# Kernel optimization log

Hardware: AMD Instinct MI355X
Metric: run time of the kernel (lower is better)

## Reference

```python
"""Two layers of a hybrid autoregressive decoder trunk with sandwich RMSNorm.

Layer 0 (even): one combined input projection feeds two parallel head groups,
  A = differential softmax attention (NoPE, causal) and
  B = chunkwise-parallel mLSTM matrix memory (exp input gate, sigmoid forget gate,
      running-max stabiliser, short causal conv on q/k).
  Each branch output is multiplied by its own SiLU gate path; outputs are
  concatenated and mapped by one output projection.
Layer 1 (odd): C = chunked gMLP spatial gating (128-position chunks, lower-triangular
  128x128 mixing matrix per channel group), multiplied by a SiLU gate path.
Every layer: x <- x + RMSNorm_post(mixer(RMSNorm_pre(x))).

Input  x: (BATCH, SEQ, D_MODEL) float32.  Output: (BATCH, SEQ, D_MODEL).
"""
import math
import jax, jax.numpy as jnp
from jax import lax

D_MODEL = 1024
BATCH = 8
SEQ = 4096
DEPTH = 2

EPS = 1e-6
DA_HEADS = 8
DA_QK_DIM = 64
DA_V_DIM = 2 * DA_QK_DIM
DA_WIDTH = DA_HEADS * DA_V_DIM
Q_BLOCK = 128
ML_HEADS = 4
ML_QK_DIM = 128
ML_V_DIM = 256
ML_WIDTH = ML_HEADS * ML_V_DIM
ML_CHUNK = 128
CONV_WIDTH = 4
SG_GROUPS = 8
SG_CHUNK = 128
SG_WIDTH = 2 * D_MODEL
SG_GROUP_DIM = SG_WIDTH // SG_GROUPS

EVEN_SIZES = (
    DA_HEADS * 2 * DA_QK_DIM,
    DA_HEADS * 2 * DA_QK_DIM,
    DA_WIDTH,
    DA_WIDTH,
    2 * ML_HEADS * ML_QK_DIM,
    ML_WIDTH,
    ML_HEADS,
    ML_HEADS,
    ML_WIDTH,
    ML_WIDTH,
)
EVEN_IN = sum(EVEN_SIZES)
ODD_SIZES = (SG_WIDTH, SG_WIDTH, SG_WIDTH)
ODD_IN = sum(ODD_SIZES)


def _split(t, sizes):
    out, off = [], 0
    for n in sizes:
        out.append(t[..., off:off + n])
        off += n
    return out


def rmsnorm(x, g):
    xf = x.astype(jnp.float32)
    y = xf * lax.rsqrt(jnp.mean(xf * xf, axis=-1, keepdims=True) + EPS)
    return (y * g.astype(jnp.float32)).astype(x.dtype)


def causal_dwconv(x, w, b):
    S = x.shape[1]
    xp = jnp.pad(x, ((0, 0), (CONV_WIDTH - 1, 0), (0, 0)))
    return sum(w[j] * xp[:, j:j + S] for j in range(CONV_WIDTH)) + b


def diff_attention(q, k, v, lam):
    B, S = q.shape[:2]
    nb = S // Q_BLOCK
    qb = (q * DA_QK_DIM ** -0.5).reshape(B, nb, Q_BLOCK, DA_HEADS, 2, DA_QK_DIM)
    qb = qb.transpose(1, 0, 3, 4, 2, 5)
    kt = k.transpose(0, 2, 3, 1, 4)
    vt = v.transpose(0, 2, 1, 3)
    k_pos = jnp.arange(S)

    def block(args):
        qi, i = args
        s = jnp.einsum('bhcqd,bhckd->bhcqk', qi, kt).astype(jnp.float32)
        q_pos = i * Q_BLOCK + jnp.arange(Q_BLOCK)
        s = jnp.where(k_pos[None, :] <= q_pos[:, None], s, -jnp.inf)
        p = jax.nn.softmax(s, axis=-1)
        a = p[:, :, 0] - lam * p[:, :, 1]
        return jnp.einsum('bhqk,bhkv->bhqv', a.astype(vt.dtype), vt)

    o = lax.map(block, (qb, jnp.arange(nb)))
    return o.transpose(1, 0, 3, 2, 4).reshape(B, S, DA_HEADS, DA_V_DIM)


def mlstm_chunkwise(q, k, v, i_pre, f_pre):
    B, S, H, dk = q.shape
    dv = v.shape[-1]
    L = ML_CHUNK
    nc = S // L
    f32 = jnp.float32

    def chunks(t):
        t = t.astype(f32).reshape(B, nc, L, H, *t.shape[3:])
        return jnp.moveaxis(t, 3, 1)

    qc = chunks(q) * dk ** -0.5
    kc = chunks(k)
    vc = chunks(v)
    ic = chunks(i_pre)
    lf = jax.nn.log_sigmoid(chunks(f_pre))
    bcum = jnp.cumsum(lf, axis=-1)
    b_last = bcum[..., -1]
    g = b_last[..., None] - bcum + ic

    def step(carry, inp):
        C, n, m = carry
        bl, gs, ks, vs = inp
        m_new = jnp.maximum(bl + m, jnp.max(gs, axis=-1))
        decay = jnp.exp(bl + m - m_new)
        w = jnp.exp(gs - m_new[..., None])
        C_new = decay[..., None, None] * C + jnp.einsum('bhl,bhlk,bhlv->bhkv', w, ks, vs)
        n_new = decay[..., None] * n + jnp.einsum('bhl,bhlk->bhk', w, ks)
        return (C_new, n_new, m_new), (C, n, m)

    init = (jnp.zeros((B, H, dk, dv), f32), jnp.zeros((B, H, dk), f32), jnp.zeros((B, H), f32))
    xs = (jnp.moveaxis(b_last, 2, 0), jnp.moveaxis(g, 2, 0),
          jnp.moveaxis(kc, 2, 0), jnp.moveaxis(vc, 2, 0))
    _, (C_prev, n_prev, m_prev) = lax.scan(step, init, xs)
    C_prev = jnp.moveaxis(C_prev, 0, 2)
    n_prev = jnp.moveaxis(n_prev, 0, 2)
    m_prev = jnp.moveaxis(m_prev, 0, 2)

    causal = jnp.tril(jnp.ones((L, L), dtype=bool))
    log_d = bcum[..., :, None] - bcum[..., None, :] + ic[..., None, :]
    log_d = jnp.where(causal, log_d, -jnp.inf)
    log_inter = bcum + m_prev[..., None]
    m_t = jnp.maximum(log_inter, jnp.max(log_d, axis=-1))
    dmat = jnp.exp(log_d - m_t[..., None])
    inter_w = jnp.exp(log_inter - m_t)
    qk = jnp.einsum('bhctd,bhcsd->bhcts', qc, kc) * dmat
    num = (jnp.einsum('bhcts,bhcsv->bhctv', qk, vc)
           + inter_w[..., None] * jnp.einsum('bhctd,bhcdv->bhctv', qc, C_prev))
    den = jnp.sum(qk, axis=-1) + inter_w * jnp.einsum('bhctd,bhcd->bhct', qc, n_prev)
    h = num / jnp.maximum(jnp.abs(den), jnp.exp(-m_t))[..., None]
    h = jnp.moveaxis(h, 1, 3).reshape(B, S, H, dv)
    return h.astype(q.dtype)


def even_mixer(h, layer, w_in, b_igate, b_fgate, conv_w, conv_b,
               lambda_q1, lambda_k1, lambda_q2, lambda_k2, da_head_g, ml_head_g, w_out):
    B, S, _ = h.shape
    p = jnp.einsum('bsd,de->bse', h, w_in)
    da_q, da_k, da_v, da_z, ml_qk, ml_v, ml_i, ml_f, ml_o, ml_z = _split(p, EVEN_SIZES)

    f32 = jnp.float32
    lam_init = 0.8 - 0.6 * math.exp(-0.3 * layer)
    lam = (jnp.exp(jnp.dot(lambda_q1.astype(f32), lambda_k1.astype(f32)))
           - jnp.exp(jnp.dot(lambda_q2.astype(f32), lambda_k2.astype(f32))) + lam_init)
    o_a = diff_attention(da_q.reshape(B, S, DA_HEADS, 2, DA_QK_DIM),
                         da_k.reshape(B, S, DA_HEADS, 2, DA_QK_DIM),
                         da_v.reshape(B, S, DA_HEADS, DA_V_DIM), lam)
    o_a = rmsnorm(o_a, da_head_g) * (1.0 - lam_init)
    y_a = o_a.reshape(B, S, DA_WIDTH) * jax.nn.silu(da_z)

    qk = jax.nn.silu(causal_dwconv(ml_qk, conv_w, conv_b))
    ml_q, ml_k = _split(qk, (ML_HEADS * ML_QK_DIM, ML_HEADS * ML_QK_DIM))
    hm = mlstm_chunkwise(ml_q.reshape(B, S, ML_HEADS, ML_QK_DIM),
                         ml_k.reshape(B, S, ML_HEADS, ML_QK_DIM),
                         ml_v.reshape(B, S, ML_HEADS, ML_V_DIM),
                         ml_i + b_igate, ml_f + b_fgate)
    hm = hm * jax.nn.sigmoid(ml_o).reshape(B, S, ML_HEADS, ML_V_DIM)
    hm = rmsnorm(hm, ml_head_g)
    y_b = hm.reshape(B, S, ML_WIDTH) * jax.nn.silu(ml_z)

    y = jnp.concatenate([y_a, y_b], axis=-1)
    return jnp.einsum('bse,ed->bsd', y, w_out)


def odd_mixer(h, sg_norm_g, w_in, w_spatial, b_spatial, w_out):
    B, S, _ = h.shape
    nc = S // SG_CHUNK
    p = jnp.einsum('bsd,de->bse', h, w_in)
    u, v, z = _split(p, ODD_SIZES)
    u = jax.nn.gelu(u)
    v = rmsnorm(jax.nn.gelu(v), sg_norm_g)
    vg = v.reshape(B, nc, SG_CHUNK, SG_GROUPS, SG_GROUP_DIM)
    causal = jnp.tril(jnp.ones((SG_CHUNK, SG_CHUNK), dtype=w_spatial.dtype))
    wm = w_spatial * causal
    vs = jnp.einsum('gts,bcsgd->bctgd', wm, vg) + b_spatial.T[None, None, :, :, None]
    y = u * vs.reshape(B, S, SG_WIDTH) * jax.nn.silu(z)
    return jnp.einsum('bse,ed->bsd', y, w_out)


def setup_inputs(seed: int = 0) -> dict:
    key = jax.random.key(seed)
    ks = jax.random.split(key, 24)
    f32 = jnp.float32

    def nrm(k, shape, scale):
        return jax.random.normal(k, shape, f32) * scale

    def gain(k, n):
        return 1.0 + 0.05 * jax.random.normal(k, (n,), f32)

    return {
        "x": nrm(ks[0], (BATCH, SEQ, D_MODEL), 1.0),
        "l0_pre_g": gain(ks[1], D_MODEL),
        "l0_w_in": nrm(ks[2], (D_MODEL, EVEN_IN), D_MODEL ** -0.5),
        "l0_b_igate": nrm(ks[3], (ML_HEADS,), 0.1),
        "l0_b_fgate": 3.0 + nrm(ks[4], (ML_HEADS,), 0.5),
        "l0_conv_w": nrm(ks[5], (CONV_WIDTH, 2 * ML_HEADS * ML_QK_DIM), CONV_WIDTH ** -0.5),
        "l0_conv_b": nrm(ks[6], (2 * ML_HEADS * ML_QK_DIM,), 0.02),
        "l0_lambda_q1": nrm(ks[7], (DA_QK_DIM,), 0.1),
        "l0_lambda_k1": nrm(ks[8], (DA_QK_DIM,), 0.1),
        "l0_lambda_q2": nrm(ks[9], (DA_QK_DIM,), 0.1),
        "l0_lambda_k2": nrm(ks[10], (DA_QK_DIM,), 0.1),
        "l0_da_head_g": gain(ks[11], DA_V_DIM),
        "l0_ml_head_g": gain(ks[12], ML_V_DIM),
        "l0_w_out": nrm(ks[13], (DA_WIDTH + ML_WIDTH, D_MODEL), (DA_WIDTH + ML_WIDTH) ** -0.5),
        "l0_post_g": gain(ks[14], D_MODEL),
        "l1_pre_g": gain(ks[15], D_MODEL),
        "l1_w_in": nrm(ks[16], (D_MODEL, ODD_IN), D_MODEL ** -0.5),
        "l1_sg_norm_g": gain(ks[17], SG_WIDTH),
        "l1_w_spatial": nrm(ks[18], (SG_GROUPS, SG_CHUNK, SG_CHUNK), SG_CHUNK ** -0.5),
        "l1_b_spatial": 1.0 + nrm(ks[19], (SG_GROUPS, SG_CHUNK), 0.1),
        "l1_w_out": nrm(ks[20], (SG_WIDTH, D_MODEL), SG_WIDTH ** -0.5),
        "l1_post_g": gain(ks[21], D_MODEL),
    }


def reference(x, l0_pre_g, l0_w_in, l0_b_igate, l0_b_fgate, l0_conv_w, l0_conv_b,
              l0_lambda_q1, l0_lambda_k1, l0_lambda_q2, l0_lambda_k2, l0_da_head_g,
              l0_ml_head_g, l0_w_out, l0_post_g,
              l1_pre_g, l1_w_in, l1_sg_norm_g, l1_w_spatial, l1_b_spatial, l1_w_out, l1_post_g):
    layers = [
        (l0_pre_g, l0_post_g, (l0_w_in, l0_b_igate, l0_b_fgate, l0_conv_w, l0_conv_b,
                               l0_lambda_q1, l0_lambda_k1, l0_lambda_q2, l0_lambda_k2,
                               l0_da_head_g, l0_ml_head_g, l0_w_out)),
        (l1_pre_g, l1_post_g, (l1_sg_norm_g, l1_w_in, l1_w_spatial, l1_b_spatial, l1_w_out)),
    ]
    h = x
    for l in range(DEPTH):
        pre_g, post_g, params = layers[l]
        hn = rmsnorm(h, pre_g)
        if l % 2 == 0:
            y = even_mixer(hn, l, *params)
        else:
            y = odd_mixer(hn, *params)
        h = h + rmsnorm(y, post_g)
    return h
```

## Files before the change

### kernel.hip

```cpp
#include <hip/hip_runtime.h>
#include <hip/hip_cooperative_groups.h>
#include <cstdio>
#include <cstdint>
namespace cg = cooperative_groups;
__device__ __forceinline__ int fresh_tid() { int t = (int)threadIdx.x; asm volatile("" : "+v"(t)); return t; }
namespace pg8 {
#define PG8_LAS __attribute__((address_space(3)))
typedef unsigned short bf16_t;
typedef short bf16x8 __attribute__((ext_vector_type(8)));
typedef float f32x4 __attribute__((ext_vector_type(4)));
typedef unsigned u32x4 __attribute__((ext_vector_type(4)));
constexpr int BM = 256, BK = 64, HALF = 128, HTB = HALF * BK * 2  , STAGE_BYTES = 8 * HTB, NXCD = 8, WGM = 8;

__host__ __device__ __forceinline__ int lds_byte(int r, int c) { const int st = (r >> 4) * 2 + (c >> 5), rr = r & 15, cc = c & 31, ob = rr * 64 + cc * 2; return st * 1024 + (ob ^ (((ob >> 9) & 1) << 5)); }
__host__ __device__ __forceinline__ void stage_rc(int b, int& R, int& C) { const int st = b / 1024, sb = b % 1024, swz = sb ^ (((sb >> 9) & 1) << 5); R = (st >> 1) * 16 + swz / 64; C = (st & 1) * 32 + (swz % 64) / 2; }
__host__ __device__ __forceinline__ int perm32(int rho) { const int n = rho >> 4, i = rho & 15; return 8 * (i >> 2) + 4 * n + (i & 3); }

struct Unit { int pm, pn; };
struct Gemm { const bf16_t* A; const bf16_t* Bt; int M, N, K, lda, ldb; };

struct StaticOrder {
    int nM, nN, nwg, G, c;
    __host__ __device__ void init(int M, int N, int G_, int c_) { nM = M / BM; nN = N / BM; nwg = nM * nN; G = G_; c = c_; }
    __host__ __device__ bool next(int i, Unit& u) const {
// ... 438 lines not shown
  for(;t+5<NT;t+=2){
    STEP(pB0,pB1,pA0,pA1,t,true,true,true);     WAIT_BAR(2); RESC(); ROT();
    STEP(pA0,pA1,pB0,pB1,t+1,true,true,true);   WAIT_BAR(2); RESC(); ROT();
  }
  #undef CMASK
  #define CMASK(P0,P1,t) do{int jb_=(t)-(NT-4); if(jb_>=0)cmask(P0,P1,jb_,qrel,hi);}while(0)
  #define ENDW(tt) do{ if((tt)+3<NT){WAIT_BAR(2);} else if((tt)+2<NT){WAIT_BAR(1);} else {WAIT_BAR(0);} }while(0)
  for(;t+1<NT;t+=2){
    STEP(pB0,pB1,pA0,pA1,t,(t+3<NT),(t+1<NT),(t+1<NT));       ENDW(t);   RESC(); ROT();
    STEP(pA0,pA1,pB0,pB1,t+1,(t+4<NT),(t+2<NT),(t+2<NT));     ENDW(t+1); RESC(); ROT();
  }
  STEP(pB0,pB1,pA0,pA1,NT-1,false,false,false); RESC();
  { float sacc=pB0[0]+pB0[1]; _Pragma("unroll") for(int r=2;r<16;++r)sacc+=pB0[r]; _Pragma("unroll") for(int r=0;r<16;++r)sacc+=pB1[r]; l_reg+=sacc;
    pw0=(u32x4){PKW(pB0,0),PKW(pB0,2),PKW(pB0,4),PKW(pB0,6)};pw1=(u32x4){PKW(pB0,8),PKW(pB0,10),PKW(pB0,12),PKW(pB0,14)};pw2=(u32x4){PKW(pB1,0),PKW(pB1,2),PKW(pB1,4),PKW(pB1,6)};pw3=(u32x4){PKW(pB1,8),PKW(pB1,10),PKW(pB1,12),PKW(pB1,14)};
    SBAR(); pv(o,vb0+sl_cur,PAF(0),PAF(1),PAF(2),PAF(3)); }
  #undef PKW
  #undef PAF
  #undef VFR
  #undef PIN
  #undef MX3
  #undef GAPA
  #undef GAPB
  #undef EX
  #undef VRD
  #undef KRD
  #undef STEP
  #undef ENDW
  {auto rr=__builtin_amdgcn_permlane32_swap(__float_as_uint(l_reg),__float_as_uint(l_reg),false,false);l_reg=__uint_as_float(rr[0])+__uint_as_float(rr[1]);}
  if(hi==0)wsf[32+r32]=l_reg;asm volatile("s_waitcnt lgkmcnt(0)":::"memory");
  float rli[16];
  #pragma unroll
  for(int r=0;r<16;++r)rli[r]=__builtin_amdgcn_rcpf(wsf[32+crow(r,hi)]);
  bf16*Ow=O+(rowbase+q0+wid*QBLK)*DM+oc;
  { bf16*stg=(bf16*)(shm+LDS_OST)+wid*2048;
    #pragma unroll
    for(int r=0;r<16;++r){const int orow=crow(r,hi);
      #pragma unroll
      for(int d0=0;d0<2;++d0)stg[orow*64+d0*32+r32]=__float2bfloat16(o[d0][r]*rli[r]);}
    asm volatile("s_waitcnt lgkmcnt(0)":::"memory");
    #pragma unroll
    for(int i=0;i<4;++i){const int row=i*8+(lane>>3),ch=lane&7; const u32x4 v=*(const u32x4*)(stg+row*64+ch*8); ATTN_STORE16(Ow+(long)row*DM+ch*8,v);} }
  asm volatile("s_waitcnt lgkmcnt(0)\n\ts_barrier":::"memory");
  #undef DMA_K
  #undef DMA_V
  #undef CMASK
  #undef START
  #undef RESC
  #undef ROT
}
constexpr int ATTN_LDS_BYTES=LDS_BYTES;
#undef SBAR
#undef WAIT_BAR
}

namespace attn_body {
struct AttnTensors { const bf16* Q; const bf16* K; const bf16* V; bf16* O; bf16* O2; };
struct AttnUnit { int bh; int qb; };
struct StaticOrder {
  int vcu;
  __device__ __forceinline__ explicit StaticOrder(int v):vcu(v){}
  __device__ __forceinline__ bool next(int i,AttnUnit&u)const{ if(i>=16)return false; const int s=vcu&7; u.bh=vcu; u.qb=(((i&1)?15-(i>>1):(i>>1))+s)&15; return true; }
};
template<class Sched,int THRL=8> __device__ __forceinline__ void attn_phase(char*lds,const AttnTensors&T,const Sched&S){
  AttnUnit u;
  for(int i=0;S.next(i,u);++i){ const int vv=u.bh, bhh=vv>>2, c=(vv>>1)&1, vh=vv&1, b=bhh>>3, h=bhh&7; attn_unit<THRL>(b,h*128+c*64,h*128+c*64,h*128+vh*64,h*128+vh*64,u.qb,T.Q,T.K,T.V,c?T.O2:T.O,lds); }
}
}

#define DI __device__ __forceinline__
#define LAS __attribute__((address_space(3)))
typedef unsigned short bf16_t;
typedef short bf16x8 __attribute__((ext_vector_type(8)));
typedef float f32x4 __attribute__((ext_vector_type(4)));
typedef float f32x16 __attribute__((ext_vector_type(16)));
typedef unsigned u32x4 __attribute__((ext_vector_type(4)));
typedef unsigned u32x2 __attribute__((ext_vector_type(2)));

constexpr int T_TOK = 32768, DM = 1024, SEQ = 4096, NB = 8;
constexpr size_t UNIT = (size_t)64 << 20, MiB = (size_t)1 << 20;
constexpr float EPS = 1e-6f;
constexpr int NTHR = 512;
constexpr int LDS_BYTES = 147456;
constexpr size_t WS_Q = 0, WS_K = UNIT, WS_V = 2 * UNIT, WS_Z = 3 * UNIT, WS_MVT = 5 * UNIT, WS_XN = 6 * UNIT, WS_MISC = 7 * UNIT;
constexpr size_t WS_Y0 = 0;
constexpr size_t WS_U = 0, WS_SZ = 2 * UNIT, WS_VT1 = 4 * UNIT, WS_Y1 = 2 * UNIT;
constexpr size_t MS_WT1 = WS_MISC, MS_WO0 = WS_MISC + 16 * MiB, MS_WUZ = WS_MISC + 20 * MiB, MS_WV = WS_MISC + 28 * MiB, MS_WO1 = WS_MISC + 32 * MiB;
constexpr size_t MS_GI = WS_MISC + 36 * MiB, MS_GF = MS_GI + 512 * 1024;
constexpr size_t MS_BCUM = WS_MISC + 37 * MiB, MS_A = MS_BCUM + 512 * 1024, MS_PM = MS_A + 512 * 1024, MS_WGT = MS_PM + 512 * 1024;
constexpr size_t MS_MPREV = WS_MISC + 39 * MiB, MS_DECAY = MS_MPREV + 4096, MS_DN = WS_MISC + 39 * MiB + 512 * 1024;
constexpr size_t MS_RSQ = WS_MISC + 40 * MiB, MS_CSQ = WS_MISC + 42 * MiB;
constexpr size_t WS_NEED = 8 * UNIT;

struct Params { const float* in[22]; float* out; unsigned char* ws; };

DI unsigned f2bf(float f) { unsigned u = __builtin_bit_cast(unsigned, f); return (u + 0x7fffu + ((u >> 16) & 1u)) >> 16; }
DI unsigned pk2(float lo, float hi) { return pg8::cvt_pk_bf16(lo, hi); }
DI float bflo(unsigned w) { return __builtin_bit_cast(float, w << 16); }
DI float bfhi(unsigned w) { return __builtin_bit_cast(float, w & 0xffff0000u); }
DI float bf2f(bf16_t h) { return __builtin_bit_cast(float, (unsigned)h << 16); }
DI void unpack8(const u32x4 w, float (&f)[8]) { f[0] = bflo(w.x); f[1] = bfhi(w.x); f[2] = bflo(w.y); f[3] = bfhi(w.y); f[4] = bflo(w.z); f[5] = bfhi(w.z); f[6] = bflo(w.w); f[7] = bfhi(w.w); }
DI u32x4 pack8(const float (&f)[8]) { u32x4 w; w.x = pk2(f[0], f[1]); w.y = pk2(f[2], f[3]); w.z = pk2(f[4], f[5]); w.w = pk2(f[6], f[7]); return w; }
DI float wave_sum(float v) {
#pragma unroll
    for (int o = 1; o < 64; o <<= 1) v += __shfl_xor(v, o);
    return v;
}
DI float silu_f(float x) { return x * __builtin_amdgcn_rcpf(1.0f + __builtin_amdgcn_exp2f(x * -1.4426950408889634f)); }
DI float sigmoid_f(float x) { return __builtin_amdgcn_rcpf(1.0f + __builtin_amdgcn_exp2f(x * -1.4426950408889634f)); }
DI int crow(int r, int hi) { return (r & 3) + 8 * (r >> 2) + 4 * hi; }
#define MFMA32(a, b, c) __builtin_amdgcn_mfma_f32_32x32x16_bf16((a), (b), (c), 0, 0, 0)
#define LDS_WAIT() asm volatile("s_waitcnt lgkmcnt(0)" ::: "memory")

DI void tr_item(const float* W, int ldw, int col0, int ncols, int K, bf16_t* WT, LAS float* scr, int item, int lane) {
    const int nblk = ncols / 32, kb = item / nblk, nb = item % nblk, k0 = 64 * kb, n0 = 32 * nb;
#pragma unroll 8
    for (int i = 0; i < 32; ++i) { const int kk = 2 * i + (lane >> 5); scr[kk * 33 + (lane & 31)] = W[(size_t)(k0 + kk) * ldw + col0 + n0 + (lane & 31)]; }
    LDS_WAIT(); asm volatile("" ::: "memory");
    const int c = lane & 7;
#pragma unroll
    for (int j = 0; j < 4; ++j) { const int n = (lane >> 3) + 8 * j; const LAS float* s = scr + (8 * c) * 33 + n;
        u32x4 o; o.x = pk2(s[0 * 33], s[1 * 33]); o.y = pk2(s[2 * 33], s[3 * 33]); o.z = pk2(s[4 * 33], s[5 * 33]); o.w = pk2(s[6 * 33], s[7 * 33]);
        *(u32x4*)(WT + (size_t)(n0 + n) * K + k0 + 8 * c) = o; }
    LDS_WAIT(); asm volatile("" ::: "memory");
}
DI void p0_prologue(const Params& P, LAS unsigned char* lds, int vcu, int G) {
    const int tid = fresh_tid(), lane = tid & 63, wave = tid >> 6;
    LAS float* scr = (LAS float*)(lds + wave * 16384);
    const int gw = vcu * 8 + wave, NGW = G * 8;
    unsigned char* ws = P.ws;
    constexpr int I_SEG = 16 * 32, I_O = 32 * 32, I_L1 = 16 * 64;
    constexpr int NITEMS = 8 * I_SEG + I_O + 3 * I_L1 + I_O;
    for (int it = gw; it < NITEMS; it += NGW) {
        int r = it;
        if (r < 8 * I_SEG) { const int seg = r / I_SEG; r -= seg * I_SEG;
            const int col0 = seg < 5 ? seg * 1024 : (seg == 5 ? 6152 : (seg == 6 ? 7176 : 5120));
            tr_item(P.in[2], 8200, col0, 1024, 1024, (bf16_t*)(ws + MS_WT1) + (size_t)seg * 1024 * 1024, scr, r, lane); continue; }
        r -= 8 * I_SEG;
        if (r < I_O) { tr_item(P.in[13], 1024, 0, 1024, 2048, (bf16_t*)(ws + MS_WO0), scr, r, lane); continue; }
        r -= I_O;
        if (r < I_L1) { tr_item(P.in[16], 6144, 0, 2048, 1024, (bf16_t*)(ws + MS_WUZ), scr, r, lane); continue; }
        r -= I_L1;
        if (r < I_L1) { tr_item(P.in[16], 6144, 4096, 2048, 1024, (bf16_t*)(ws + MS_WUZ) + (size_t)2048 * 1024, scr, r, lane); continue; }
        r -= I_L1;
        if (r < I_L1) { tr_item(P.in[16], 6144, 2048, 2048, 1024, (bf16_t*)(ws + MS_WV), scr, r, lane); continue; }
        r -= I_L1;
        tr_item(P.in[20], 1024, 0, 1024, 2048, (bf16_t*)(ws + MS_WO1), scr, r, lane);
    }
    const float* x = P.in[0]; const float* pre_g = P.in[1]; const float* w_in = P.in[2];
    f32x4 g4[4], wg[4][4][2];
#pragma unroll
    for (int j = 0; j < 4; ++j) { g4[j] = *(const f32x4*)(pre_g + 4 * lane + 256 * j);
#pragma unroll
        for (int e = 0; e < 4; ++e) { const float* p = w_in + (size_t)(4 * lane + 256 * j + e) * 8200 + 6144; wg[j][e][0] = *(const f32x4*)p; wg[j][e][1] = *(const f32x4*)(p + 4); } }
    const f32x4 bi = *(const f32x4*)P.in[3], bff = *(const f32x4*)P.in[4];
    bf16_t* XN = (bf16_t*)(ws + WS_XN); float* gi = (float*)(ws + MS_GI); float* gf = (float*)(ws + MS_GF);
    for (int m = gw; m < T_TOK; m += NGW) {
        const f32x4* xr = (const f32x4*)(x + (size_t)m * DM) + lane;
        f32x4 v[4]; float ss = 0.f;
#pragma unroll
        for (int j = 0; j < 4; ++j) { v[j] = xr[64 * j]; ss += (v[j].x * v[j].x + v[j].y * v[j].y) + (v[j].z * v[j].z + v[j].w * v[j].w); }
        const float rstd = 1.0f / sqrtf(wave_sum(ss) * (1.f / DM) + EPS);
        unsigned long long* o8 = (unsigned long long*)(XN + (size_t)m * DM) + lane;
        f32x4 p0 = (f32x4){0.f, 0.f, 0.f, 0.f}, p1 = p0;
#pragma unroll
        for (int j = 0; j < 4; ++j) { const f32x4 xn = v[j] * rstd * g4[j];
            o8[64 * j] = (unsigned long long)pk2(xn.x, xn.y) | ((unsigned long long)pk2(xn.z, xn.w) << 32);
#pragma unroll
            for (int e = 0; e < 4; ++e) { p0 += xn[e] * wg[j][e][0]; p1 += xn[e] * wg[j][e][1]; } }
#pragma unroll
        for (int e = 0; e < 4; ++e) { p0[e] = wave_sum(p0[e]); p1[e] = wave_sum(p1[e]); }
        if (lane == 0) { *(f32x4*)(gi + (size_t)m * 4) = p0 + bi; *(f32x4*)(gf + (size_t)m * 4) = p1 + bff; }
    }
}

DI void gate_scan(const Params& P, LAS unsigned char* lds, int bh) {
    const int tid = fresh_tid(); const int b = bh >> 2, h = bh & 3;
    LAS float* lf = (LAS float*)lds; LAS float* ic = lf + 4096; LAS float* bc = ic + 4096; LAS float* aa = bc + 4096;
    LAS float* cbl = aa + 4096; LAS float* cgm = cbl + 32; LAS float* cmp = cgm + 32; LAS float* cmn = cmp + 32;
    unsigned char* ws = P.ws;
    const float* gi = (const float*)(ws + MS_GI); const float* gf = (const float*)(ws + MS_GF);
    for (int i = 0; i < 8; ++i) { const int pos = i * NTHR + tid; const size_t row = (size_t)b * SEQ + pos; const float f = gf[row * 4 + h];
        lf[pos] = fminf(f, 0.f) - log1pf(expf(-fabsf(f))); ic[pos] = gi[row * 4 + h]; }
    __syncthreads();
    for (int i = 0; i < 8; ++i) { const int pos = i * NTHR + tid; const int c0 = pos & ~127; float s = 0.f; for (int j = c0; j <= pos; ++j) s += lf[j]; bc[pos] = s; aa[pos] = ic[pos] - s; }
    __syncthreads();
    if (tid < 32) { const float bl = bc[tid * 128 + 127]; float gm = -INFINITY; for (int j = 0; j < 128; ++j) gm = fmaxf(gm, aa[tid * 128 + j]); cbl[tid] = bl; cgm[tid] = bl + gm; }
    __syncthreads();
    if (tid == 0) { float m = 0.f; float* mp = (float*)(ws + MS_MPREV) + bh * 32; float* dc = (float*)(ws + MS_DECAY) + bh * 32;
        for (int c = 0; c < 32; ++c) { cmp[c] = m; const float mn = fmaxf(cbl[c] + m, cgm[c]); const float de = expf(cbl[c] + m - mn); cmn[c] = mn; mp[c] = m; dc[c] = de; m = mn; } }
    __syncthreads();
    float* o_bc = (float*)(ws + MS_BCUM) + (size_t)bh * SEQ; float* o_a = (float*)(ws + MS_A) + (size_t)bh * SEQ; float* o_pm = (float*)(ws + MS_PM) + (size_t)bh * SEQ; float* o_w = (float*)(ws + MS_WGT) + (size_t)bh * SEQ;
    for (int i = 0; i < 8; ++i) { const int pos = i * NTHR + tid; const int c = pos >> 7; const float w = expf(cbl[c] + aa[pos] - cmn[c]); float pmx = cmp[c];
        for (int j = c * 128; j <= pos; ++j) pmx = fmaxf(pmx, aa[j]);
        o_bc[pos] = bc[pos]; o_a[pos] = aa[pos]; o_pm[pos] = pmx; o_w[pos] = w; }
    __syncthreads();
}

DI void conv8(const bf16_t* src, const float* cw, const float* cb, int b, int t, int ch, float (&o)[8]) {
    const f32x4 b0 = *(const f32x4*)(cb + ch), b1 = *(const f32x4*)(cb + ch + 4);
    float acc[8] = {b0.x, b0.y, b0.z, b0.w, b1.x, b1.y, b1.z, b1.w};
#pragma unroll
    for (int j = 0; j < 4; ++j) { const int tt = t - 3 + j;
        if (tt >= 0) { const u32x4 xw = *(const u32x4*)(src + ((size_t)b * SEQ + tt) * 1024 + ch); float xf[8]; unpack8(xw, xf);
            const f32x4 w0 = *(const f32x4*)(cw + j * 1024 + ch), w1 = *(const f32x4*)(cw + j * 1024 + ch + 4);
            acc[0] += w0.x * xf[0]; acc[1] += w0.y * xf[1]; acc[2] += w0.z * xf[2]; acc[3] += w0.w * xf[3];
            acc[4] += w1.x * xf[4]; acc[5] += w1.y * xf[5]; acc[6] += w1.z * xf[6]; acc[7] += w1.w * xf[7]; } }
#pragma unroll
    for (int e = 0; e < 8; ++e) o[e] = silu_f(acc[e]);
}

constexpr int KP = 136;
DI void mlstm_i_unit(const Params& P, LAS unsigned char* lds, int bh, int c) {
    const int tid = fresh_tid(), lane = tid & 63, w = tid >> 6, l32 = lane & 31, hi = lane >> 5;
    const int b = bh >> 2, h = bh & 3; const size_t tok0 = (size_t)b * SEQ + c * 128;
    unsigned char* ws = P.ws;
    const bf16_t* MQK = (const bf16_t*)P.out; const bf16_t* MVT = (const bf16_t*)(ws + WS_MVT);
    const float* wgt = (const float*)(ws + MS_WGT) + (size_t)bh * SEQ + c * 128;
    LAS bf16_t* KT = (LAS bf16_t*)lds;
    bf16x8 av[8]; { const bf16_t* vp = MVT + (size_t)(h * 256 + 32 * w + l32) * T_TOK + tok0 + 8 * hi;
#pragma unroll
        for (int ks = 0; ks < 8; ++ks) av[ks] = *(const bf16x8*)(vp + 16 * ks); }
    for (int i = 0; i < 4; ++i) { const int task = i * NTHR + tid, d8 = task & 15, s = task >> 4; float o[8];
        conv8(MQK, P.in[5], P.in[6], b, c * 128 + s, 512 + h * 128 + d8 * 8, o); const float wv = wgt[s];
#pragma unroll
        for (int e = 0; e < 8; ++e) KT[(d8 * 8 + e) * KP + s] = (bf16_t)f2bf(o[e] * wv); }
    __syncthreads();
    f32x16 acc[4];
#pragma unroll
    for (int db = 0; db < 4; ++db) { acc[db] = (f32x16){};
#pragma unroll
        for (int ks = 0; ks < 8; ++ks) { const bf16x8 bf = *(const LAS bf16x8*)(KT + (32 * db + l32) * KP + 16 * ks + 8 * hi); acc[db] = MFMA32(av[ks], bf, acc[db]); } }
    bf16_t* dst = (bf16_t*)(ws + WS_XN) + ((size_t)(bh * 32 + c) * 256) * 128;
#pragma unroll
    for (int db = 0; db < 4; ++db)
#pragma unroll
        for (int r = 0; r < 16; ++r) dst[(size_t)(32 * w + crow(r, hi)) * 128 + 32 * db + l32] = (bf16_t)f2bf(acc[db][r]);
    { const int d = tid >> 2, q = tid & 3; float s = 0.f;
        for (int j = 0; j < 32; ++j) s += bf2f(KT[d * KP + 32 * q + j]);
        s += __shfl_xor(s, 1); s += __shfl_xor(s, 2);
        if (q == 0) ((float*)(ws + MS_DN))[(size_t)(bh * 32 + c) * 128 + d] = s; }
    __syncthreads();
}

DI void mlstm_scan(const Params& P, int vcu, int G) {
    unsigned char* ws = P.ws; const float* decay = (const float*)(ws + MS_DECAY);
    for (int gid = vcu * NTHR + fresh_tid(); gid < 32 * 4096; gid += G * NTHR) {
        const int bh = gid >> 12, e8 = gid & 4095;
// ... 155 lines not shown
    const float* csq = (const float*)(ws + MS_CSQ);
    LAS bf16_t* AW = (LAS bf16_t*)lds; LAS float* stage = (LAS float*)lds; LAS float* rs = (LAS float*)(lds + 133120);
    bf16x8 bv[8]; { const bf16_t* vp = VT + (size_t)(g * 256 + 32 * w + l32) * T_TOK + tok0 + 8 * hi;
#pragma unroll
        for (int ks = 0; ks < 8; ++ks) bv[ks] = *(const bf16x8*)(vp + 16 * ks); }
    if (tid < 128) { float s = 0.f; for (int p = 0; p < 16; ++p) s += csq[(size_t)p * T_TOK + tok0 + tid]; rs[tid] = 1.0f / sqrtf(s * (1.f / 2048.f) + EPS); }
    __syncthreads();
    const float* wsp = P.in[18] + (size_t)g * 128 * 128;
    for (int i = 0; i < 8; ++i) { const int task = i * NTHR + tid, s4 = task & 31, t = task >> 5; const f32x4 wv = *(const f32x4*)(wsp + t * 128 + s4 * 4); float o[4];
#pragma unroll
        for (int e = 0; e < 4; ++e) { const int s = s4 * 4 + e; o[e] = (s <= t) ? wv[e] * rs[s] : 0.f; }
        u32x2 pk; pk.x = pk2(o[0], o[1]); pk.y = pk2(o[2], o[3]); *(LAS u32x2*)(AW + t * KP + s4 * 4) = pk; }
    __syncthreads();
    f32x16 acc[4];
    const float gn = P.in[17][g * 256 + 32 * w + l32];
#pragma unroll
    for (int tb = 0; tb < 4; ++tb) { acc[tb] = (f32x16){};
#pragma unroll
        for (int ks = 0; ks < 8; ++ks) { if (ks < 2 * (tb + 1)) { const bf16x8 a = *(const LAS bf16x8*)(AW + (32 * tb + l32) * KP + 16 * ks + 8 * hi); acc[tb] = MFMA32(a, bv[ks], acc[tb]); } } }
    __syncthreads();
    const float* bsp = P.in[19] + g * 128;
#pragma unroll
    for (int tb = 0; tb < 4; ++tb)
#pragma unroll
        for (int r = 0; r < 16; ++r) { const int t = 32 * tb + crow(r, hi); stage[t * SP_F + 32 * w + l32] = acc[tb][r] * gn + bsp[t]; }
    __syncthreads();
    for (int i = 0; i < 8; ++i) { const int task = i * NTHR + tid, d8 = task & 31, t = task >> 5;
        const f32x4 h0 = *(const LAS f32x4*)(stage + t * SP_F + d8 * 8), h1 = *(const LAS f32x4*)(stage + t * SP_F + d8 * 8 + 4); const float vs[8] = {h0.x, h0.y, h0.z, h0.w, h1.x, h1.y, h1.z, h1.w};
        const size_t o = (tok0 + t) * 2048 + g * 256 + d8 * 8; float uf[8], zf[8]; unpack8(*(const u32x4*)(U + o), uf); unpack8(*(const u32x4*)(SZ + o), zf); float y[8];
#pragma unroll
        for (int e = 0; e < 8; ++e) y[e] = uf[e] * vs[e] * zf[e];
        *(u32x4*)(U + o) = pack8(y); }
    __syncthreads();
}

#ifndef PHM
#define PHM 0xFFFF
#endif
typedef const __attribute__((address_space(4))) Params* KParamsPtr;
DI KParamsPtr launder_kp(KParamsPtr p) { asm volatile("" : "+s"(p)); return p; }
DI Params load_params(KParamsPtr p) { Params r;
#pragma unroll
    for (int i = 0; i < 22; ++i) r.in[i] = p->in[i];
    r.out = p->out; r.ws = p->ws; return r; }
#define LOADP() const Params P = load_params(launder_kp(kp_)); unsigned char* const ws = P.ws; unsigned char* const ob = (unsigned char*)P.out; (void)ws; (void)ob
__global__ void __launch_bounds__(NTHR, 2) mega_fwd(Params Pk_unused) {
    KParamsPtr kp_ = (KParamsPtr)__builtin_amdgcn_kernarg_segment_ptr();
    extern __shared__ __attribute__((aligned(16))) unsigned char lds_raw[];
    LAS unsigned char* lds = (LAS unsigned char*)lds_raw;
    cg::grid_group grid = cg::this_grid();
    const int G = gridDim.x, bx = blockIdx.x;
    const int vcu = (G % 8 == 0) ? (bx % 8) * (G / 8) + bx / 8 : bx;
    typedef pg8::bf16_t pbf;

    if constexpr ((PHM >> 0) & 1) { LOADP();
    p0_prologue(P, lds, vcu, G);
    }
    grid.sync();
    if constexpr ((PHM >> 1) & 1) { LOADP();
    for (int bh = bx; bh < 32; bh += G) gate_scan(P, lds, bh);
    { pg8::Gemm g{(const pbf*)(ws + WS_XN), (const pbf*)(ws + MS_WT1), T_TOK, 7168, 1024, 1024, 1024}; pg8::StaticOrder S; S.init(T_TOK, 7168, G, bx);
      pg8::Epi1 E{ws, ob, attn_body::C2};
      pg8::gemm_phase<pg8::Epi1, pg8::StaticOrder, true, true>(lds, g, S, E); }
    { pg8::Gemm g{(const pbf*)(ws + MS_WT1) + (size_t)7168 * 1024, (const pbf*)(ws + WS_XN), 1024, T_TOK, 1024, 1024, 1024}; pg8::StaticOrder S; S.init(1024, T_TOK, G, bx);
      pg8::EpiT<0, false> E{(pbf*)(ws + WS_MVT), T_TOK, nullptr, T_TOK};
      pg8::gemm_phase<pg8::EpiT<0, false>, pg8::StaticOrder, true, true>(lds, g, S, E); }
    }
    grid.sync();
    if constexpr ((PHM >> 2) & 1) { LOADP();
    for (int u = vcu; u < 1024; u += G) mlstm_i_unit(P, lds, u >> 5, u & 31);
    }
    grid.sync();
    if constexpr ((PHM >> 3) & 1) { LOADP();
    mlstm_scan(P, vcu, G);
    }
    grid.sync();
    if constexpr ((PHM >> 4) & 1) { LOADP();
    for (int u = vcu; u < 1024; u += G) mlstm_out_unit(P, lds, u >> 5, u & 31);
    }
    grid.sync();
    if constexpr ((PHM >> 5) & 1) { LOADP();
    { const attn_body::AttnTensors AT{(const attn_body::bf16*)(ws + WS_Q), (const attn_body::bf16*)(ws + WS_K), (const attn_body::bf16*)(ws + WS_V), (attn_body::bf16*)(ob), (attn_body::bf16*)(ob + UNIT)};
      for (int v = vcu; v < 256; v += G) { const attn_body::StaticOrder S(v); attn_body::attn_phase<attn_body::StaticOrder>((char*)lds_raw, AT, S); } }
    }
    grid.sync();
    if constexpr ((PHM >> 6) & 1) { LOADP();
    da_combine(P, lds, vcu, G);
    }
    grid.sync();
    if constexpr ((PHM >> 7) & 1) { LOADP();
    { pg8::Gemm g{(const pbf*)(ws + WS_Z), (const pbf*)(ws + MS_WO0), T_TOK, 1024, 2048, 2048, 2048}; pg8::StaticOrder S; S.init(T_TOK, 1024, G, bx);
      pg8::EpiY E{(pbf*)(ws + WS_Y0), (float*)(ws + MS_RSQ), T_TOK};
      pg8::gemm_phase<pg8::EpiY, pg8::StaticOrder, true, true>(lds, g, S, E); }
    }
    grid.sync();
    if constexpr ((PHM >> 8) & 1) { LOADP();
    resid_rows<true>(P.in[0], (const bf16_t*)(ws + WS_Y0), (const float*)(ws + MS_RSQ), P.in[14], P.in[15], P.out, (bf16_t*)(ws + WS_XN), vcu, G);
    }
    grid.sync();
    if constexpr ((PHM >> 9) & 1) { LOADP();
    { pg8::Gemm g{(const pbf*)(ws + WS_XN), (const pbf*)(ws + MS_WUZ), T_TOK, 4096, 1024, 1024, 1024}; pg8::StaticOrder S; S.init(T_TOK, 4096, G, bx);
      pg8::EpiUZ E{(pbf*)(ws + WS_U), (pbf*)(ws + WS_SZ)};
      pg8::gemm_phase<pg8::EpiUZ, pg8::StaticOrder, true, true>(lds, g, S, E); }
    { pg8::Gemm g{(const pbf*)(ws + MS_WV), (const pbf*)(ws + WS_XN), 2048, T_TOK, 1024, 1024, 1024}; pg8::StaticOrder S; S.init(2048, T_TOK, G, bx);
      pg8::EpiT<1, true> E{(pbf*)(ws + WS_VT1), T_TOK, (float*)(ws + MS_CSQ), T_TOK};
      pg8::gemm_phase<pg8::EpiT<1, true>, pg8::StaticOrder, true, true>(lds, g, S, E); }
    }
    grid.sync();
    if constexpr ((PHM >> 10) & 1) { LOADP();
    for (int u = vcu; u < 2048; u += G) spatial_unit(P, lds, u >> 3, u & 7);
    }
    grid.sync();
    if constexpr ((PHM >> 11) & 1) { LOADP();
    { pg8::Gemm g{(const pbf*)(ws + WS_U), (const pbf*)(ws + MS_WO1), T_TOK, 1024, 2048, 2048, 2048}; pg8::StaticOrder S; S.init(T_TOK, 1024, G, bx);
      pg8::EpiY E{(pbf*)(ws + WS_Y1), (float*)(ws + MS_RSQ), T_TOK};
      pg8::gemm_phase<pg8::EpiY, pg8::StaticOrder, true, true>(lds, g, S, E); }
    }
    grid.sync();
    if constexpr ((PHM >> 12) & 1) { LOADP();
    resid_rows<false>(P.out, (const bf16_t*)(ws + WS_Y1), (const float*)(ws + MS_RSQ), P.in[21], nullptr, P.out, nullptr, vcu, G);
    }
}

extern "C" void kernel_launch(void* const* d_in, const int* in_sizes, int n_in, void* d_out, int out_size, void* d_ws, size_t ws_size, hipStream_t stream) {
    static int grid = 0;
    if (grid == 0) {
        if (n_in != 22 || ws_size < WS_NEED || out_size != T_TOK * DM) { fprintf(stderr, "kernel_launch: unexpected shapes (n_in %d, out %d, ws %zu)\n", n_in, out_size, ws_size); grid = -1; return; }
        int dev = 0, cus = 0, per_cu = 0;
        hipGetDevice(&dev); hipDeviceGetAttribute(&cus, hipDeviceAttributeMultiprocessorCount, dev);
        hipFuncSetAttribute((const void*)mega_fwd, hipFuncAttributeMaxDynamicSharedMemorySize, LDS_BYTES);
        if (hipOccupancyMaxActiveBlocksPerMultiprocessor(&per_cu, (const void*)mega_fwd, NTHR, LDS_BYTES) != hipSuccess || per_cu < 1) per_cu = 1;
        (void)hipGetLastError();
        grid = cus * 1;
        if (grid <= 0) grid = 256;
    }
    if (grid < 0) return;
    Params p{};
    for (int i = 0; i < 22; ++i) p.in[i] = (const float*)d_in[i];
    p.out = (float*)d_out; p.ws = (unsigned char*)d_ws;
    void* args[] = {&p};
    hipError_t e = hipLaunchCooperativeKernel((const void*)mega_fwd, dim3(grid), dim3(NTHR), args, LDS_BYTES, stream);
    if (e != hipSuccess) fprintf(stderr, "cooperative launch failed: %s (grid %d)\n", hipGetErrorString(e), grid);
}
```

Before: 2.781 ms.

## Replace grid syncs with hierarchical per-XCD barrier, rework gate scan and attention schedule

Replaces the eleven cooperative grid.sync calls after the prologue with a custom two-level barrier: blocks first count arrivals per XCD and then one representative per XCD joins a top-level counter, with spin timeouts as a safety exit. The mLSTM gate scan is rewritten from serial per-position LDS loops into register-resident warp shuffle prefix sums and prefix maxima with vectorised stores. The attention phase schedule becomes a flat work list that assigns units by XCD so related heads share an XCD. This aims to cut barrier latency and serial scan work, but adds a hand-rolled barrier whose memory ordering and timeout fallback could be fragile.

```diff
diff --git a/kernel.hip b/kernel.hip
--- a/kernel.hip
+++ b/kernel.hip
@@ -514,14 +514,83 @@
 #undef SBAR
 #undef WAIT_BAR
 }
+#define LAS __attribute__((address_space(3)))
+#define XB_TMO      128
+#define XB_XCNT(j)  (256  + 64 * (j))
+#define XB_XSUB(j)  (1280 + 64 * (j))
+#define XB_XGEN(j)  (2304 + 64 * (j))
+#define XB_TOP      3328
+#define XB_TOPGEN   3392
+#define XCD_BAR_WORDS 3456
+#define XB_SPIN_CAP (1u << 18)
+
+__device__ __forceinline__ unsigned xb_ld(unsigned* p)              { return __hip_atomic_load(p, __ATOMIC_RELAXED, __HIP_MEMORY_SCOPE_AGENT); }
+__device__ __forceinline__ unsigned xb_add(unsigned* p, unsigned v) { return __hip_atomic_fetch_add(p, v, __ATOMIC_RELAXED, __HIP_MEMORY_SCOPE_AGENT); }
+__device__ __forceinline__ unsigned xb_xcc_id() { return (unsigned)__builtin_amdgcn_s_getreg((3 << 11) | 20) & 0xFu; }
+#define XB_SPIN(cond, bar) do { unsigned _sp = 0; while (cond) { __builtin_amdgcn_s_sleep(1); \
+    if ((++_sp & 255u) == 0u) { if (xb_ld(&(bar)[XB_TMO])) break; if (_sp > XB_SPIN_CAP) { atomicAdd(&(bar)[XB_TMO], 1u); break; } } } } while (0)
+
+struct XcdBarrier {
+    unsigned* bar; unsigned x;
+    volatile LAS unsigned* st;
+};
+
+__device__ __forceinline__ XcdBarrier xcd_barrier_post(unsigned* bar, volatile LAS unsigned* st) {
+    XcdBarrier b; b.bar = bar; b.x = xb_xcc_id(); b.st = st;
+    if (fresh_tid() == 0) (void)xb_add(&bar[XB_XCNT(b.x)], 1u);
+    return b;
+}
+__device__ __forceinline__ void xcd_barrier_complete(unsigned* bar, unsigned x, unsigned& nloc, unsigned& nx) {
+    const unsigned G = gridDim.x * gridDim.y * gridDim.z;
+    unsigned sum, cnt, mine, sp = 0u;
+    for (;;) {
+        sum = 0u; cnt = 0u; mine = 0u;
+#pragma unroll
+        for (unsigned j = 0; j < 16; ++j) { const unsigned c = xb_ld(&bar[XB_XCNT(j)]); sum += c; cnt += (c > 0u) ? 1u : 0u; mine = (j == x) ? c : mine; }
+        if (sum == G) break;
+        __builtin_amdgcn_s_sleep(1);
+        if ((++sp & 255u) == 0u) { if (xb_ld(&bar[XB_TMO])) break; if (sp > XB_SPIN_CAP) { atomicAdd(&bar[XB_TMO], 1u); break; } }
+    }
+    nloc = mine > 0u ? mine : 1u; nx = cnt > 0u ? cnt : 1u;
+}
+
+__device__ __forceinline__ void xcd_barrier(const XcdBarrier& b) {
+    asm volatile("s_waitcnt vmcnt(0)" ::: "memory");
+    __syncthreads();
+    if (fresh_tid() == 0) {
+        unsigned* bar = b.bar;
+        __builtin_amdgcn_s_waitcnt(0);
+        unsigned nloc = b.st[0], nx = b.st[1];
+        if (nloc == 0u) { xcd_barrier_complete(bar, b.x, nloc, nx); b.st[0] = nloc; b.st[1] = nx; }
+        const unsigned old = xb_add(&bar[XB_XSUB(b.x)], 1u);
+        const unsigned gen = old / nloc;
+        if (old + 1u == (gen + 1u) * nloc) {
+            __builtin_amdgcn_fence(__ATOMIC_RELEASE, "agent");
+            asm volatile("s_waitcnt vmcnt(0)" ::: "memory");
+            const unsigned og = xb_add(&bar[XB_TOP], 1u);
+            const unsigned tg = og / nx;
+            if (og + 1u == (tg + 1u) * nx) xb_add(&bar[XB_TOPGEN], 1u);
+            else XB_SPIN(xb_ld(&bar[XB_TOPGEN]) == tg, bar);
+            __builtin_amdgcn_fence(__ATOMIC_ACQUIRE, "agent");
+            xb_add(&bar[XB_XGEN(b.x)], 1u);
+            asm volatile("s_waitcnt vmcnt(0)" ::: "memory");
+        } else {
+            XB_SPIN(xb_ld(&bar[XB_XGEN(b.x)]) == gen, bar);
+            __builtin_amdgcn_fence(__ATOMIC_ACQUIRE, "agent");
+            asm volatile("s_waitcnt vmcnt(0)" ::: "memory");
+        }
+    }
+    __syncthreads();
+}
 
 namespace attn_body {
 struct AttnTensors { const bf16* Q; const bf16* K; const bf16* V; bf16* O; bf16* O2; };
 struct AttnUnit { int bh; int qb; };
 struct StaticOrder {
-  int vcu;
-  __device__ __forceinline__ explicit StaticOrder(int v):vcu(v){}
-  __device__ __forceinline__ bool next(int i,AttnUnit&u)const{ if(i>=16)return false; const int s=vcu&7; u.bh=vcu; u.qb=(((i&1)?15-(i>>1):(i>>1))+s)&15; return true; }
+  int vcu, G;
+  __device__ __forceinline__ explicit StaticOrder(int v,int g):vcu(v),G(g){}
+  __device__ __forceinline__ bool next(int i,AttnUnit&u)const{ const int n=i*G+vcu; if(n>=4096)return false; const int cu=n&255, ii=n>>8, xcd=cu>>5, j=cu&31, s=j&7;
+    u.bh=((xcd*8+(ii>>1))<<2)|(j>>3); u.qb=(ii&1)?15-s:s; return true; }
 };
 template<class Sched,int THRL=8> __device__ __forceinline__ void attn_phase(char*lds,const AttnTensors&T,const Sched&S){
   AttnUnit u;
@@ -551,6 +620,7 @@
 constexpr size_t MS_BCUM = WS_MISC + 37 * MiB, MS_A = MS_BCUM + 512 * 1024, MS_PM = MS_A + 512 * 1024, MS_WGT = MS_PM + 512 * 1024;
 constexpr size_t MS_MPREV = WS_MISC + 39 * MiB, MS_DECAY = MS_MPREV + 4096, MS_DN = WS_MISC + 39 * MiB + 512 * 1024;
 constexpr size_t MS_RSQ = WS_MISC + 40 * MiB, MS_CSQ = WS_MISC + 42 * MiB;
+constexpr size_t MS_BAR = WS_MISC + 44 * MiB;
 constexpr size_t WS_NEED = 8 * UNIT;
 
 struct Params { const float* in[22]; float* out; unsigned char* ws; };
@@ -636,25 +706,41 @@
 }
 
 DI void gate_scan(const Params& P, LAS unsigned char* lds, int bh) {
-    const int tid = fresh_tid(); const int b = bh >> 2, h = bh & 3;
-    LAS float* lf = (LAS float*)lds; LAS float* ic = lf + 4096; LAS float* bc = ic + 4096; LAS float* aa = bc + 4096;
-    LAS float* cbl = aa + 4096; LAS float* cgm = cbl + 32; LAS float* cmp = cgm + 32; LAS float* cmn = cmp + 32;
+    const int tid = fresh_tid(), l15 = tid & 15, ch = tid >> 4; const int b = bh >> 2, h = bh & 3;
+    LAS float* cbl = (LAS float*)lds; LAS float* cgm = cbl + 32; LAS float* cmp = cgm + 32; LAS float* cmn = cmp + 32;
     unsigned char* ws = P.ws;
     const float* gi = (const float*)(ws + MS_GI); const float* gf = (const float*)(ws + MS_GF);
-    for (int i = 0; i < 8; ++i) { const int pos = i * NTHR + tid; const size_t row = (size_t)b * SEQ + pos; const float f = gf[row * 4 + h];
-        lf[pos] = fminf(f, 0.f) - log1pf(expf(-fabsf(f))); ic[pos] = gi[row * 4 + h]; }
-    __syncthreads();
-    for (int i = 0; i < 8; ++i) { const int pos = i * NTHR + tid; const int c0 = pos & ~127; float s = 0.f; for (int j = c0; j <= pos; ++j) s += lf[j]; bc[pos] = s; aa[pos] = ic[pos] - s; }
-    __syncthreads();
-    if (tid < 32) { const float bl = bc[tid * 128 + 127]; float gm = -INFINITY; for (int j = 0; j < 128; ++j) gm = fmaxf(gm, aa[tid * 128 + j]); cbl[tid] = bl; cgm[tid] = bl + gm; }
+    float cs[8], aa[8], pmx[8]; float run = 0.f;
+#pragma unroll
+    for (int j = 0; j < 8; ++j) { const size_t row = (size_t)b * SEQ + 8 * tid + j; const float f = gf[row * 4 + h];
+        run += fminf(f, 0.f) - log1pf(expf(-fabsf(f))); cs[j] = run; aa[j] = gi[row * 4 + h]; }
+    float incl = run;
+#pragma unroll
+    for (int d = 1; d < 16; d <<= 1) { const float v = __shfl_up(incl, d, 16); if (l15 >= d) incl += v; }
+    const float excl = incl - run; const float bl = __shfl(incl, 15, 16);
+    float amax = -INFINITY;
+#pragma unroll
+    for (int j = 0; j < 8; ++j) { cs[j] += excl; aa[j] -= cs[j]; amax = fmaxf(amax, aa[j]); pmx[j] = amax; }
+    float pin = amax;
+#pragma unroll
+    for (int d = 1; d < 16; d <<= 1) { const float v = __shfl_up(pin, d, 16); if (l15 >= d) pin = fmaxf(pin, v); }
+    float pex = __shfl_up(pin, 1, 16); if (l15 == 0) pex = -INFINITY;
+    const float gmax = __shfl(pin, 15, 16);
+    if (l15 == 0) { cbl[ch] = bl; cgm[ch] = bl + gmax; }
     __syncthreads();
     if (tid == 0) { float m = 0.f; float* mp = (float*)(ws + MS_MPREV) + bh * 32; float* dc = (float*)(ws + MS_DECAY) + bh * 32;
         for (int c = 0; c < 32; ++c) { cmp[c] = m; const float mn = fmaxf(cbl[c] + m, cgm[c]); const float de = expf(cbl[c] + m - mn); cmn[c] = mn; mp[c] = m; dc[c] = de; m = mn; } }
     __syncthreads();
-    float* o_bc = (float*)(ws + MS_BCUM) + (size_t)bh * SEQ; float* o_a = (float*)(ws + MS_A) + (size_t)bh * SEQ; float* o_pm = (float*)(ws + MS_PM) + (size_t)bh * SEQ; float* o_w = (float*)(ws + MS_WGT) + (size_t)bh * SEQ;
-    for (int i = 0; i < 8; ++i) { const int pos = i * NTHR + tid; const int c = pos >> 7; const float w = expf(cbl[c] + aa[pos] - cmn[c]); float pmx = cmp[c];
-        for (int j = c * 128; j <= pos; ++j) pmx = fmaxf(pmx, aa[j]);
-        o_bc[pos] = bc[pos]; o_a[pos] = aa[pos]; o_pm[pos] = pmx; o_w[pos] = w; }
+    const float mprev = cmp[ch], mnew = cmn[ch];
+    float pm[8], wv[8];
+#pragma unroll
+    for (int j = 0; j < 8; ++j) { pm[j] = fmaxf(fmaxf(mprev, pex), pmx[j]); wv[j] = expf(bl + aa[j] - mnew); }
+    const size_t o = (size_t)bh * SEQ + 8 * tid;
+    float* o_bc = (float*)(ws + MS_BCUM) + o; float* o_a = (float*)(ws + MS_A) + o; float* o_pm = (float*)(ws + MS_PM) + o; float* o_w = (float*)(ws + MS_WGT) + o;
+    *(f32x4*)o_bc = (f32x4){cs[0], cs[1], cs[2], cs[3]}; *(f32x4*)(o_bc + 4) = (f32x4){cs[4], cs[5], cs[6], cs[7]};
+    *(f32x4*)o_a = (f32x4){aa[0], aa[1], aa[2], aa[3]}; *(f32x4*)(o_a + 4) = (f32x4){aa[4], aa[5], aa[6], aa[7]};
+    *(f32x4*)o_pm = (f32x4){pm[0], pm[1], pm[2], pm[3]}; *(f32x4*)(o_pm + 4) = (f32x4){pm[4], pm[5], pm[6], pm[7]};
+    *(f32x4*)o_w = (f32x4){wv[0], wv[1], wv[2], wv[3]}; *(f32x4*)(o_w + 4) = (f32x4){wv[4], wv[5], wv[6], wv[7]};
     __syncthreads();
 }
 
@@ -916,11 +1002,17 @@
     const int G = gridDim.x, bx = blockIdx.x;
     const int vcu = (G % 8 == 0) ? (bx % 8) * (G / 8) + bx / 8 : bx;
     typedef pg8::bf16_t pbf;
+    volatile LAS unsigned* xst = (volatile LAS unsigned*)(lds + LDS_BYTES - 16);
+    if (fresh_tid() == 0) { xst[0] = 0u; xst[1] = 0u; }
+    __syncthreads();
 
     if constexpr ((PHM >> 0) & 1) { LOADP();
+    if (bx == 0) { unsigned* bw = (unsigned*)(ws + MS_BAR); for (int i = fresh_tid(); i < XCD_BAR_WORDS; i += NTHR) bw[i] = 0u; }
     p0_prologue(P, lds, vcu, G);
     }
     grid.sync();
+    XcdBarrier xbar; { const Params Pb = load_params(launder_kp(kp_)); xbar = xcd_barrier_post((unsigned*)(Pb.ws + MS_BAR), xst); }
+
     if constexpr ((PHM >> 1) & 1) { LOADP();
     for (int bh = bx; bh < 32; bh += G) gate_scan(P, lds, bh);
     { pg8::Gemm g{(const pbf*)(ws + WS_XN), (const pbf*)(ws + MS_WT1), T_TOK, 7168, 1024, 1024, 1024}; pg8::StaticOrder S; S.init(T_TOK, 7168, G, bx);
@@ -930,38 +1022,38 @@
       pg8::EpiT<0, false> E{(pbf*)(ws + WS_MVT), T_TOK, nullptr, T_TOK};
       pg8::gemm_phase<pg8::EpiT<0, false>, pg8::StaticOrder, true, true>(lds, g, S, E); }
     }
-    grid.sync();
+    xcd_barrier(xbar);
     if constexpr ((PHM >> 2) & 1) { LOADP();
     for (int u = vcu; u < 1024; u += G) mlstm_i_unit(P, lds, u >> 5, u & 31);
     }
-    grid.sync();
+    xcd_barrier(xbar);
     if constexpr ((PHM >> 3) & 1) { LOADP();
     mlstm_scan(P, vcu, G);
     }
-    grid.sync();
+    xcd_barrier(xbar);
     if constexpr ((PHM >> 4) & 1) { LOADP();
     for (int u = vcu; u < 1024; u += G) mlstm_out_unit(P, lds, u >> 5, u & 31);
     }
-    grid.sync();
+    xcd_barrier(xbar);
     if constexpr ((PHM >> 5) & 1) { LOADP();
     { const attn_body::AttnTensors AT{(const attn_body::bf16*)(ws + WS_Q), (const attn_body::bf16*)(ws + WS_K), (const attn_body::bf16*)(ws + WS_V), (attn_body::bf16*)(ob), (attn_body::bf16*)(ob + UNIT)};
-      for (int v = vcu; v < 256; v += G) { const attn_body::StaticOrder S(v); attn_body::attn_phase<attn_body::StaticOrder>((char*)lds_raw, AT, S); } }
-    }
-    grid.sync();
+      const attn_body::StaticOrder S(vcu, G); attn_body::attn_phase<attn_body::StaticOrder>((char*)lds_raw, AT, S); }
+    }
+    xcd_barrier(xbar);
     if constexpr ((PHM >> 6) & 1) { LOADP();
     da_combine(P, lds, vcu, G);
     }
-    grid.sync();
+    xcd_barrier(xbar);
     if constexpr ((PHM >> 7) & 1) { LOADP();
     { pg8::Gemm g{(const pbf*)(ws + WS_Z), (const pbf*)(ws + MS_WO0), T_TOK, 1024, 2048, 2048, 2048}; pg8::StaticOrder S; S.init(T_TOK, 1024, G, bx);
       pg8::EpiY E{(pbf*)(ws + WS_Y0), (float*)(ws + MS_RSQ), T_TOK};
       pg8::gemm_phase<pg8::EpiY, pg8::StaticOrder, true, true>(lds, g, S, E); }
     }
-    grid.sync();
+    xcd_barrier(xbar);
     if constexpr ((PHM >> 8) & 1) { LOADP();
     resid_rows<true>(P.in[0], (const bf16_t*)(ws + WS_Y0), (const float*)(ws + MS_RSQ), P.in[14], P.in[15], P.out, (bf16_t*)(ws + WS_XN), vcu, G);
     }
-    grid.sync();
+    xcd_barrier(xbar);
     if constexpr ((PHM >> 9) & 1) { LOADP();
     { pg8::Gemm g{(const pbf*)(ws + WS_XN), (const pbf*)(ws + MS_WUZ), T_TOK, 4096, 1024, 1024, 1024}; pg8::StaticOrder S; S.init(T_TOK, 4096, G, bx);
       pg8::EpiUZ E{(pbf*)(ws + WS_U), (pbf*)(ws + WS_SZ)};
@@ -970,17 +1062,17 @@
       pg8::EpiT<1, true> E{(pbf*)(ws + WS_VT1), T_TOK, (float*)(ws + MS_CSQ), T_TOK};
       pg8::gemm_phase<pg8::EpiT<1, true>, pg8::StaticOrder, true, true>(lds, g, S, E); }
     }
-    grid.sync();
+    xcd_barrier(xbar);
     if constexpr ((PHM >> 10) & 1) { LOADP();
     for (int u = vcu; u < 2048; u += G) spatial_unit(P, lds, u >> 3, u & 7);
     }
-    grid.sync();
+    xcd_barrier(xbar);
     if constexpr ((PHM >> 11) & 1) { LOADP();
     { pg8::Gemm g{(const pbf*)(ws + WS_U), (const pbf*)(ws + MS_WO1), T_TOK, 1024, 2048, 2048, 2048}; pg8::StaticOrder S; S.init(T_TOK, 1024, G, bx);
       pg8::EpiY E{(pbf*)(ws + WS_Y1), (float*)(ws + MS_RSQ), T_TOK};
       pg8::gemm_phase<pg8::EpiY, pg8::StaticOrder, true, true>(lds, g, S, E); }
     }
-    grid.sync();
+    xcd_barrier(xbar);
     if constexpr ((PHM >> 12) & 1) { LOADP();
     resid_rows<false>(P.out, (const bf16_t*)(ws + WS_Y1), (const float*)(ws + MS_RSQ), P.in[21], nullptr, P.out, nullptr, vcu, G);
     }
```

Measured after the change: 2.485 ms. 10.6% less time.
